# Optimization experiments

Hardware: AMD Instinct MI355X
Metric: run time of the kernel (lower is better)

## Reference

```python
"""Hybrid bidirectional encoder trunk: 4 layers of a Hymba-style parallel-head-group block.

Per layer (pre-RMSNorm, plain residual adds):
  x = x + 1/2 * SwiGLU_1(RMSNorm(x))                      (macaron half-step FFN, before mixing)
  h = RMSNorm(x); [v_pool | q | k | v] = h @ W_in          (ONE combined input projection)
     head group A (256 ch, 4 channel groups): multi-scale centred mean pooling (2/4/8/16) minus token,
                                              per-group linear map, per-channel scale
     head group B (768 ch, 12 heads x 64): partial-rotary dilated sliding-window attention, every head runs
                                              the (128,1),(512,4),(2048,16) branches, merged by softmax denominators
  x = x + concat(A, B) @ W_out                             (ONE output projection)
  x = x + 1/2 * SwiGLU_2(RMSNorm(x))                      (macaron half-step FFN, after mixing)
Final RMSNorm.

Inputs : x (BATCH, SEQ, D_MODEL) float32, positions (BATCH, SEQ) int32, per-layer stacked weights.
Output : (BATCH, SEQ, D_MODEL).
"""
import jax, jax.numpy as jnp
from jax import lax
import numpy as np

D_MODEL = 1024
BATCH = 8
SEQ = 2048
DEPTH = 4

MIX_WIDTH = D_MODEL
POOL_WIDTH = MIX_WIDTH // 4
POOL_WINDOWS = (2, 4, 8, 16)
POOL_GROUPS = len(POOL_WINDOWS)
POOL_GROUP_DIM = POOL_WIDTH // POOL_GROUPS
HEAD_DIM = 64
ATTN_WIDTH = MIX_WIDTH - POOL_WIDTH
N_HEADS = ATTN_WIDTH // HEAD_DIM
DILATED_PATTERNS = ((128, 1), (512, 4), (2048, 16))
ROPE_THETA = 500000.0
ROPE_DIM = HEAD_DIM // 4
D_FF = 2816
IN_PROJ_WIDTH = POOL_WIDTH + 3 * ATTN_WIDTH
NORM_EPS = 1e-6
MASK_VALUE = -1e30


def rmsnorm(x, g):
    xf = x.astype(jnp.float32)
    y = xf * lax.rsqrt(jnp.mean(xf * xf, axis=-1, keepdims=True) + NORM_EPS)
    return (y * g.astype(jnp.float32)).astype(x.dtype)


def swiglu(h, w_gate, w_up, w_down):
    return (jax.nn.silu(h @ w_gate) * (h @ w_up)) @ w_down


def rope_tables(positions):
    inv_freq = ROPE_THETA ** (-jnp.arange(0, ROPE_DIM, 2, dtype=jnp.float32) / ROPE_DIM)
    ang = positions.astype(jnp.float32)[..., None] * inv_freq
    return jnp.cos(ang)[:, :, None, :], jnp.sin(ang)[:, :, None, :]


def apply_partial_rope(t, cos, sin):
    tf = t.astype(jnp.float32)
    half = ROPE_DIM // 2
    t1, t2, rest = tf[..., :half], tf[..., half:ROPE_DIM], tf[..., ROPE_DIM:]
    rot = jnp.concatenate([t1 * cos - t2 * sin, t2 * cos + t1 * sin, rest], axis=-1)
    return rot.astype(t.dtype)


def multiscale_pool(v, pool_w, pool_scale):
    """v (B, S, POOL_WIDTH). Channel group g: centred mean over POOL_WINDOWS[g] positions
    (offsets -w/2 .. w/2-1, clipped at the borders, averaged over valid positions) minus the token,
    then per-group linear map and per-channel scale."""
    B, S, _ = v.shape
    vf = v.astype(jnp.float32).reshape(B, S, POOL_GROUPS, POOL_GROUP_DIM)
    cs = jnp.pad(lax.cumsum(vf, axis=1), ((0, 0), (1, 0), (0, 0), (0, 0)))
    pos = jnp.arange(S)
    means = []
    for g, w in enumerate(POOL_WINDOWS):
        lo = jnp.maximum(pos - w // 2, 0)
        hi = jnp.minimum(pos + w - 1 - w // 2, S - 1)
        cnt = (hi - lo + 1).astype(jnp.float32)
        means.append((cs[:, hi + 1, g] - cs[:, lo, g]) / cnt[None, :, None])
    pooled = jnp.stack(means, axis=2)
    diff = (pooled - vf).astype(v.dtype)
    y = jnp.einsum('bsgc,gcd->bsgd', diff, pool_w).reshape(B, S, POOL_WIDTH)
    return y * pool_scale


def dilated_branch(q, k, v, window, dilation):
    """Bidirectional dilated sliding window: query i attends to i + dilation*m, |m| <= window/(2*dilation).
    Keys are gathered by stride via the residue-class reshape (i = t*dilation + r), then a banded
    block sweep on the compressed sequence. Returns unnormalised numerator (B,S,H,Dh), row max (B,S,H),
    softmax denominator (B,S,H), all float32."""
    B, S, H, Dh = q.shape
    half = window // (2 * dilation)
    blk = half
    L = S // dilation
    nb = -(-L // blk)
    Lp = nb * blk

    def to_compressed(t):
        t = t.astype(jnp.float32).reshape(B, L, dilation, H, Dh)
        return jnp.pad(t, ((0, 0), (0, Lp - L), (0, 0), (0, 0), (0, 0)))

    def band(t):
        tp = jnp.pad(t, ((0, 0), (blk, blk), (0, 0), (0, 0), (0, 0)))
        tp = tp.reshape(B, nb + 2, blk, dilation, H, Dh)
        return jnp.concatenate([tp[:, :-2], tp[:, 1:-1], tp[:, 2:]], axis=2)

    qb = to_compressed(q).reshape(B, nb, blk, dilation, H, Dh)
    kb = band(to_compressed(k))
    vb = band(to_compressed(v))

    t_idx = jnp.arange(nb)[:, None] * blk + jnp.arange(blk)[None, :]
    j_idx = jnp.arange(nb)[:, None] * blk - blk + jnp.arange(3 * blk)[None, :]
    jj = j_idx[:, None, :]
    valid = (jnp.abs(jj - t_idx[:, :, None]) <= half) & (jj >= 0) & (jj < L)

    scale = 1.0 / np.sqrt(Dh)
    s = jnp.einsum('bnqrhd,bnkrhd->bnrhqk', qb, kb) * scale
    s = jnp.where(valid[None, :, None, None], s, MASK_VALUE)
    m = jnp.max(s, axis=-1, keepdims=True)
    p = jnp.exp(s - m)
    denom = jnp.sum(p, axis=-1)
    num = jnp.einsum('bnrhqk,bnkrhd->bnqrhd', p, vb)

    num = num.reshape(B, Lp, dilation, H, Dh)[:, :L].reshape(B, S, H, Dh)

    def stat_back(t):
        t = jnp.transpose(t, (0, 1, 4, 2, 3)).reshape(B, Lp, dilation, H)
        return t[:, :L].reshape(B, S, H)

    return num, stat_back(m[..., 0]), stat_back(denom)


def dilated_mixture_attention(q, k, v):
    """LongNet mixture of dilations: each head runs every (window, dilation) branch; branch outputs are
    combined with weights proportional to their softmax denominators (stable form via common max)."""
    branches = [dilated_branch(q, k, v, w, d) for (w, d) in DILATED_PATTERNS]
    m_all = jnp.stack([b[1] for b in branches], axis=0)
    wts = jnp.exp(m_all - jnp.max(m_all, axis=0, keepdims=True))
    num = sum(wts[i][..., None] * branches[i][0] for i in range(len(branches)))
    den = sum(wts[i] * branches[i][2] for i in range(len(branches)))
    return (num / den[..., None]).astype(q.dtype)


def setup_inputs(seed: int = 0) -> dict:
    key = jax.random.key(seed)
    ks = jax.random.split(key, 20)
    f32 = jnp.float32

    def normal(k, shape, fan_in):
        return jax.random.normal(k, shape, f32) * (fan_in ** -0.5)

    def gain(k, shape):
        return jnp.ones(shape, f32) + 0.02 * jax.random.normal(k, shape, f32)

    x = jax.random.normal(ks[0], (BATCH, SEQ, D_MODEL), f32)
    start = jax.random.randint(ks[1], (BATCH, 1), 0, 4096, dtype=jnp.int32)
    positions = start + jnp.arange(SEQ, dtype=jnp.int32)[None, :]
    return {
        "x": x,
        "positions": positions,
        "ffn1_norm": gain(ks[2], (DEPTH, D_MODEL)),
        "ffn1_w_gate": normal(ks[3], (DEPTH, D_MODEL, D_FF), D_MODEL),
        "ffn1_w_up": normal(ks[4], (DEPTH, D_MODEL, D_FF), D_MODEL),
        "ffn1_w_down": normal(ks[5], (DEPTH, D_FF, D_MODEL), D_FF),
        "mix_norm": gain(ks[6], (DEPTH, D_MODEL)),
        "w_in": normal(ks[7], (DEPTH, D_MODEL, IN_PROJ_WIDTH), D_MODEL),
        "pool_w": normal(ks[8], (DEPTH, POOL_GROUPS, POOL_GROUP_DIM, POOL_GROUP_DIM), POOL_GROUP_DIM),
        "pool_scale": gain(ks[9], (DEPTH, POOL_WIDTH)),
        "w_out": normal(ks[10], (DEPTH, MIX_WIDTH, D_MODEL), MIX_WIDTH),
        "ffn2_norm": gain(ks[11], (DEPTH, D_MODEL)),
        "ffn2_w_gate": normal(ks[12], (DEPTH, D_MODEL, D_FF), D_MODEL),
        "ffn2_w_up": normal(ks[13], (DEPTH, D_MODEL, D_FF), D_MODEL),
        "ffn2_w_down": normal(ks[14], (DEPTH, D_FF, D_MODEL), D_FF),
        "final_norm": gain(ks[15], (D_MODEL,)),
    }


def reference(x, positions, ffn1_norm, ffn1_w_gate, ffn1_w_up, ffn1_w_down, mix_norm, w_in,
              pool_w, pool_scale, w_out, ffn2_norm, ffn2_w_gate, ffn2_w_up, ffn2_w_down, final_norm):
    B, S, _ = x.shape
    cos, sin = rope_tables(positions)
    for l in range(DEPTH):
        x = x + 0.5 * swiglu(rmsnorm(x, ffn1_norm[l]), ffn1_w_gate[l], ffn1_w_up[l], ffn1_w_down[l])

        h = rmsnorm(x, mix_norm[l])
        proj = h @ w_in[l]
        v_pool = proj[..., :POOL_WIDTH]
        q = proj[..., POOL_WIDTH:POOL_WIDTH + ATTN_WIDTH].reshape(B, S, N_HEADS, HEAD_DIM)
        k = proj[..., POOL_WIDTH + ATTN_WIDTH:POOL_WIDTH + 2 * ATTN_WIDTH].reshape(B, S, N_HEADS, HEAD_DIM)
        v = proj[..., POOL_WIDTH + 2 * ATTN_WIDTH:].reshape(B, S, N_HEADS, HEAD_DIM)

        y_pool = multiscale_pool(v_pool, pool_w[l], pool_scale[l])
        q = apply_partial_rope(q, cos, sin)
        k = apply_partial_rope(k, cos, sin)
        y_attn = dilated_mixture_attention(q, k, v).reshape(B, S, ATTN_WIDTH)

        mixed = jnp.concatenate([y_pool.astype(x.dtype), y_attn.astype(x.dtype)], axis=-1)
        x = x + mixed @ w_out[l]

        x = x + 0.5 * swiglu(rmsnorm(x, ffn2_norm[l]), ffn2_w_gate[l], ffn2_w_up[l], ffn2_w_down[l])
    return rmsnorm(x, final_norm)
```

## Files before the change

kernel.hip:

```cpp
#include <hip/hip_runtime.h>
#include <hip/hip_cooperative_groups.h>
#include <cstdio>
#include <cstdint>
#include <cmath>
namespace cg = cooperative_groups;
namespace pg8 {
#define PG8_LAS __attribute__((address_space(3)))
typedef unsigned short bf16_t;
typedef short bf16x8 __attribute__((ext_vector_type(8)));
typedef float f32x4 __attribute__((ext_vector_type(4)));
typedef unsigned u32x4 __attribute__((ext_vector_type(4)));
constexpr int BM = 256, BK = 64, HALF = 128, HTB = HALF * BK * 2  , STAGE_BYTES = 8 * HTB, NXCD = 8, WGM = 8;

__host__ __device__ __forceinline__ int lds_byte(int r, int c) { const int st = (r >> 4) * 2 + (c >> 5), rr = r & 15, cc = c & 31, ob = rr * 64 + cc * 2; return st * 1024 + (ob ^ (((ob >> 9) & 1) << 5)); }
__host__ __device__ __forceinline__ void stage_rc(int b, int& R, int& C) { const int st = b / 1024, sb = b % 1024, swz = sb ^ (((sb >> 9) & 1) << 5); R = (st >> 1) * 16 + swz / 64; C = (st & 1) * 32 + (swz % 64) / 2; }
__host__ __device__ __forceinline__ int perm32(int rho) { const int n = rho >> 4, i = rho & 15; return 8 * (i >> 2) + 4 * n + (i & 3); }

struct Unit { int pm, pn, par, roff; };
struct Gemm { const bf16_t* A; const bf16_t* Bt; int M, N, K, nkt; };

struct StaticOrder {
    int nM, nN, nwg, G, c, imax;
    __host__ __device__ void init(int M, int N, int G_, int c_) { nM = M / BM; nN = N / BM; nwg = nM * nN; G = G_; c = c_; imax = 1 << 30; }
    __host__ __device__ void decode(long L, Unit& u) const {
// ... 137 lines not shown
#undef PG8_BAR
#undef PG8_SCHED
}
}

constexpr int DM = 1024, BATCH = 8, SEQ = 2048, DEPTH = 4, M = BATCH * SEQ;
constexpr int DFF = 2816, NGU = 2 * DFF, NIN = 2560, AW = 768, PWD = 256, NH = 12, HD = 64;
constexpr float NORM_EPS = 1e-6f;
constexpr float QSCALE = 0.125f * 1.4426950408889634f;

#define GAS __attribute__((address_space(1)))
#define LAS __attribute__((address_space(3)))
typedef unsigned short bf16_t;
typedef unsigned u32x4 __attribute__((ext_vector_type(4)));
typedef unsigned u32x2 __attribute__((ext_vector_type(2)));
typedef float f32x4 __attribute__((ext_vector_type(4)));
typedef float f32x16 __attribute__((ext_vector_type(16)));
typedef short bf16x8 __attribute__((ext_vector_type(8)));
typedef short s16x4 __attribute__((ext_vector_type(4)));

constexpr size_t MiB = 1u << 20;
constexpr size_t W_GU = (size_t)NGU * DM * 2, W_D = (size_t)DM * DFF * 2, W_IN = (size_t)NIN * DM * 2, W_OUT = (size_t)DM * DM * 2;
constexpr size_t LW_GU1 = 0, LW_D1 = LW_GU1 + W_GU, LW_IN = LW_D1 + W_D, LW_OUT = LW_IN + W_IN, LW_GU2 = LW_OUT + W_OUT, LW_D2 = LW_GU2 + W_GU, LW_SIZE = LW_D2 + W_D;
static_assert(LW_SIZE == 40 * MiB, "per-layer weight block");
constexpr size_t WS_W = 0;
constexpr size_t WS_XB = 160 * MiB;
constexpr size_t WS_A = 192 * MiB;
__host__ __device__ constexpr size_t off_q(int b) { return WS_A + (size_t)b * 8 * MiB; }
__host__ __device__ constexpr size_t off_vp(int b) { return WS_A + 4 * MiB + (size_t)b * 10 * MiB; }
__host__ __device__ constexpr size_t off_k(int b) { return WS_A + 5 * MiB + (size_t)b * 8 * MiB; }
__host__ __device__ constexpr size_t off_v(int b) { return WS_A + 8 * MiB + (size_t)b * 8 * MiB; }
__host__ __device__ constexpr size_t off_mix(int b) { return WS_A + (size_t)b * 7 * MiB; }
constexpr size_t WS_O = 280 * MiB;
constexpr size_t WS_STAT = 352 * MiB;
constexpr size_t WS_SSQ = 357 * MiB;
constexpr size_t WS_ROPE = 358 * MiB;
constexpr size_t WS_CTL = 359 * MiB, CTL_BYTES = 32768;
constexpr size_t WS_END = 360 * MiB;
static_assert((size_t)M * DFF * 2 <= 88 * MiB && (size_t)3 * M * NH * 2 * 4 <= 5 * MiB, "ws map");

struct Args {
    const float* x; const int* pos;
    const float *n1, *g1, *u1, *d1, *nm, *win, *pw, *ps, *wout, *n2, *g2, *u2, *d2, *nf;
    float* out; unsigned char* ws;
    float inv_freq[8];
    int never, pad;
};

namespace epi {
using pg8::Unit; using pg8::BM; using pg8::HALF;
__device__ __forceinline__ float rinv_of(const float* P, int row) {
    const f32x4* p = (const f32x4*)(P + (size_t)row * 16);
    const f32x4 a = p[0], b = p[1], c = p[2], d = p[3];
    const float s = ((a[0] + a[1]) + (a[2] + a[3])) + ((b[0] + b[1]) + (b[2] + b[3])) + ((c[0] + c[1]) + (c[2] + c[3])) + ((d[0] + d[1]) + (d[2] + d[3]));
    return __builtin_amdgcn_rsqf(s * (1.0f / DM) + NORM_EPS);
}
template <class Base> struct RinvOrder : Base {
    const float* P; LAS float* tab;
    __device__ __forceinline__ void a_ready(const Unit& u) const { int t = threadIdx.x; asm volatile("" : "+v"(t)); if (t < 256 - u.roff) tab[u.par * 256 + t] = rinv_of(P, u.pm * BM + u.roff + t); }
};
__device__ __forceinline__ float silu_mul(float g, float u) {
    const float e = __builtin_amdgcn_exp2f(-1.4426950408889634f * g);
    return g * __builtin_amdgcn_rcpf(1.0f + e) * u;
}
template <int NAI> struct EpiSwiGLU {
    static constexpr bool PERM = true, AFTER_DRAIN = false;
    bf16_t* O; const LAS float* tab;
    __device__ __forceinline__ void operator()(const f32x4 (&acc)[2][2][4][2], const Unit& u, int wr, int wc, int fr, int fq) const {
        const int row0 = u.pm * BM + u.roff + wr * 64 + fr, col0 = u.pn * HALF + wc * 32 + 8 * fq;
#pragma unroll
        for (int ai = 0; ai < NAI; ++ai)
#pragma unroll
            for (int m = 0; m < 4; ++m) {
                const int row = row0 + ai * HALF + m * 16; const float ri = tab[u.par * 256 + ai * HALF + wr * 64 + m * 16 + fr];
                const f32x4 g0 = acc[ai][0][m][0] * ri, g1 = acc[ai][0][m][1] * ri, u0 = acc[ai][1][m][0] * ri, u1 = acc[ai][1][m][1] * ri;
                u32x4 w;
                w.x = pg8::cvt_pk_bf16(silu_mul(g0[0], u0[0]), silu_mul(g0[1], u0[1])); w.y = pg8::cvt_pk_bf16(silu_mul(g0[2], u0[2]), silu_mul(g0[3], u0[3]));
                w.z = pg8::cvt_pk_bf16(silu_mul(g1[0], u1[0]), silu_mul(g1[1], u1[1])); w.w = pg8::cvt_pk_bf16(silu_mul(g1[2], u1[2]), silu_mul(g1[3], u1[3]));
                *(u32x4*)(O + (size_t)row * DFF + col0) = w;
                if (m & 1) asm volatile("" ::: "memory");
            }
    }
};
struct EpiResid {
    static constexpr bool PERM = true, AFTER_DRAIN = false;
    const float* Xin; float* X; bf16_t* XB; float* P; float scale;
    __device__ __forceinline__ void operator()(const f32x4 (&acc)[2][2][4][2], const Unit& u, int wr, int wc, int fr, int fq) const {
        const int row0 = u.pm * BM + wr * 64 + fr, col0 = u.pn * BM + wc * 32 + 8 * fq;
#pragma unroll
        for (int g2 = 0; g2 < 4; ++g2) {
            const int ai = g2 >> 1;
            f32x4 xa[2][2][2];
#pragma unroll
            for (int mm = 0; mm < 2; ++mm)
#pragma unroll
                for (int bj = 0; bj < 2; ++bj) { const float* xp = Xin + (size_t)(row0 + ai * HALF + ((g2 & 1) * 2 + mm) * 16) * DM + col0 + bj * HALF; xa[mm][bj][0] = *(const f32x4*)xp; xa[mm][bj][1] = *(const f32x4*)(xp + 4); }
#pragma unroll
            for (int mm = 0; mm < 2; ++mm) {
                const int m = (g2 & 1) * 2 + mm;
                const int row = row0 + ai * HALF + m * 16; float ss = 0.f;
#pragma unroll
                for (int bj = 0; bj < 2; ++bj) {
                    const f32x4 a = xa[mm][bj][0] + acc[ai][bj][m][0] * scale, b = xa[mm][bj][1] + acc[ai][bj][m][1] * scale;
                    float* xp = X + (size_t)row * DM + col0 + bj * HALF;
                    *(f32x4*)xp = a; *(f32x4*)(xp + 4) = b;
                    u32x4 w; w.x = pg8::cvt_pk_bf16(a[0], a[1]); w.y = pg8::cvt_pk_bf16(a[2], a[3]); w.z = pg8::cvt_pk_bf16(b[0], b[1]); w.w = pg8::cvt_pk_bf16(b[2], b[3]);
                    *(u32x4*)(XB + (size_t)row * DM + col0 + bj * HALF) = w;
                    ss += (a[0] * a[0] + a[1] * a[1]) + (a[2] * a[2] + a[3] * a[3]) + (b[0] * b[0] + b[1] * b[1]) + (b[2] * b[2] + b[3] * b[3]);
                }
                ss += __shfl_xor(ss, 16); ss += __shfl_xor(ss, 32);
                if (fq == 0) P[(size_t)row * 16 + u.pn * 4 + wc] = ss;
            }
            asm volatile("" ::: "memory");
        }
    }
};
template <int NAI> struct EpiProj {
    static constexpr bool PERM = true, AFTER_DRAIN = false;
    bf16_t *VP, *Q, *K, *V; const LAS float* tab; const float* CS;
    __device__ __forceinline__ void operator()(const f32x4 (&acc)[2][2][4][2], const Unit& u, int wr, int wc, int fr, int fq) const {
        const int pn = u.pn;
        bf16_t* dst; int ld, cb;
        if (pn == 0) { dst = VP; ld = PWD; cb = 0; } else if (pn < 4) { dst = Q; ld = AW; cb = (pn - 1) * 256; } else if (pn < 7) { dst = K; ld = AW; cb = (pn - 4) * 256; } else { dst = V; ld = AW; cb = (pn - 7) * 256; }
        const bool ropetile = (pn >= 1 && pn <= 6);
        const bool ropelane = ropetile && !(wc & 1) && (fq < 2);
        const float sgn = (fq == 0) ? -1.f : 1.f;
        const float qs = (pn >= 1 && pn < 4) ? QSCALE : 1.f;
        const int row0 = u.pm * BM + u.roff + wr * 64 + fr, col0 = cb + wc * 32 + 8 * fq;
#pragma unroll
        for (int ai = 0; ai < NAI; ++ai)
#pragma unroll
            for (int m = 0; m < 4; ++m) {
                const int row = row0 + ai * HALF + m * 16; const float ri = tab[u.par * 256 + ai * HALF + wr * 64 + m * 16 + fr];
                f32x4 c0 = {1.f, 1.f, 1.f, 1.f}, c1 = c0, s0 = {0.f, 0.f, 0.f, 0.f}, s1 = s0;
                if (ropelane) { const f32x4* cs = (const f32x4*)(CS + (size_t)row * 16); c0 = cs[0]; c1 = cs[1]; s0 = cs[2]; s1 = cs[3]; }
#pragma unroll
                for (int bj = 0; bj < 2; ++bj) {
                    f32x4 v0 = acc[ai][bj][m][0] * ri, v1 = acc[ai][bj][m][1] * ri;
                    if (ropetile) {
                        f32x4 p0, p1;
// ... 80 lines not shown
            if (t0 < 32) {
#pragma unroll
                for (int r = 0; r < 16; ++r) s[1][r] = -INFINITY;
            }
        }
        if (t0 + 96 > L) {
#pragma unroll
            for (int r = 0; r < 16; ++r) s[4][r] = -INFINITY;
            if (t0 + 64 > L) {
#pragma unroll
                for (int r = 0; r < 16; ++r) s[3][r] = -INFINITY;
            }
        }
    }
    float mx = s[2][0];
#pragma unroll
    for (int ht = 0; ht < 5; ++ht)
#pragma unroll
        for (int r = 0; r < 16; ++r) mx = fmaxf(mx, s[ht][r]);
    mx = fmaxf(mx, __shfl_xor(mx, 32));
    float lsum = 0.f;
#pragma unroll
    for (int ht = 0; ht < 5; ++ht)
#pragma unroll
        for (int r = 0; r < 16; ++r) { const float p = __builtin_amdgcn_exp2f(s[ht][r] - mx); s[ht][r] = p; lsum += p; }
    lsum += __shfl_xor(lsum, 32);
#pragma unroll
    for (int g = 0; g < 10; ++g) {
        const int ht = g >> 1, rb = (g & 1) * 8;
        pw[g].x = pg8::cvt_pk_bf16(s[ht][rb + 0], s[ht][rb + 1]); pw[g].y = pg8::cvt_pk_bf16(s[ht][rb + 2], s[ht][rb + 3]); pw[g].z = pg8::cvt_pk_bf16(s[ht][rb + 4], s[ht][rb + 5]); pw[g].w = pg8::cvt_pk_bf16(s[ht][rb + 6], s[ht][rb + 7]);
    }
    mx_o = mx; l_o = lsum;
}
__device__ __forceinline__ void compute_b(LAS unsigned char* lds, const UD& x, unsigned char* ws, int wid, int lane, const u32x4 (&pw)[10], float mx, float lsum) {
    const int r32 = lane & 31, hi = lane >> 5;
    int d, L, cls, t0, sbase; wave_geo(x, wid, d, L, cls, t0, sbase);
    const size_t tokb = (size_t)x.b * SEQ;
    const size_t qtok = tokb + (size_t)(t0 + r32) * d + cls;
    f32x16 o[2]; o[0] = f32x16{}; o[1] = f32x16{};
    const int vlane = ((lane >> 4) & 1) * 32 + (lane & 3) * 8 + (4 * hi + ((lane & 15) >> 2)) * 64;
#pragma unroll
    for (int g = 0; g < 10; ++g) {
        const bf16x8 pa = __builtin_bit_cast(bf16x8, pw[g]);
#pragma unroll
        for (int d0 = 0; d0 < 2; ++d0) {
            const LAS unsigned char* vp = lds + L_V + d0 * VDS + (sbase + 16 * g) * 64 + vlane;
            const s16x4 lo = vtr(vp), hh = vtr(vp + 512);
            const bf16x8 vf = (bf16x8){lo[0], lo[1], lo[2], lo[3], hh[0], hh[1], hh[2], hh[3]};
            o[d0] = __builtin_amdgcn_mfma_f32_32x32x16_bf16(pa, vf, o[d0], 0, 0, 0);
        }
    }
    LAS float* wsf = (LAS float*)(lds + L_WS + wid * 256);
    LAS bf16_t* stg = (LAS bf16_t*)(lds + L_OST + wid * 4096);
    if (hi == 0) {
        wsf[r32] = lsum;
        float* st = (float*)(ws + WS_STAT) + (((size_t)x.br * M + qtok) * NH + x.h) * 2; st[0] = mx; st[1] = lsum;
    }
    asm volatile("s_waitcnt lgkmcnt(0)" ::: "memory");
#pragma unroll
    for (int r = 0; r < 16; ++r) {
        const int qrow = crow(r, hi); const float rl = __builtin_amdgcn_rcpf(wsf[qrow]);
        const unsigned a = pg8::cvt_pk_bf16(o[0][r] * rl, o[1][r] * rl);
        stg[qrow * 64 + r32] = (bf16_t)(a & 0xffffu); stg[qrow * 64 + 32 + r32] = (bf16_t)(a >> 16);
    }
    asm volatile("s_waitcnt lgkmcnt(0)" ::: "memory");
    bf16_t* Ob = (bf16_t*)(ws + WS_O) + (size_t)x.br * M * AW;
#pragma unroll
    for (int i = 0; i < 4; ++i) {
        const int row = i * 8 + (lane >> 3), ch = lane & 7;
        const u32x4 v = *(const LAS u32x4*)(stg + row * 64 + ch * 8);
        *(u32x4*)(Ob + (tokb + (size_t)(t0 + row) * d + cls) * AW + x.h * HD + ch * 8) = v;
    }
}
__device__ __forceinline__ void phase(LAS unsigned char* lds, unsigned char* ws, int first, int step, int limit) {
    int tid_ = threadIdx.x; asm volatile("" : "+v"(tid_));
    const int tid = tid_, lane = tid & 63; const int wid = __builtin_amdgcn_readfirstlane(tid >> 6);
    if (first >= limit) return;
    u32x4 val[14];
    load_kv(val, decode(first), ws, tid);
    for (int uid = first; uid < limit; uid += step) {
        const UD x = decode(uid);
        bf16x8 qr[4]; load_q(qr, x, ws, wid, lane & 31, lane >> 5);
        store_kv(lds, val, tid);
        __syncthreads();
        u32x4 pw[10]; float mx, lsum;
        compute_a(lds, x, qr, wid, lane, pw, mx, lsum);
        if (uid + step < limit) load_kv(val, decode(uid + step), ws, tid);
        compute_b(lds, x, ws, wid, lane, pw, mx, lsum);
        __syncthreads();
    }
}
}

__device__ __forceinline__ float bf2f(unsigned short h) { return __uint_as_float((unsigned)h << 16); }
__device__ __forceinline__ float wave_sum(float v) {
#pragma unroll
    for (int o = 1; o < 64; o <<= 1) v += __shfl_xor(v, o);
    return v;
}
__device__ __forceinline__ unsigned f2bf(float f) { unsigned u = __float_as_uint(f); return (u + 0x7fffu + ((u >> 16) & 1u)) >> 16; }
__device__ __forceinline__ unsigned pk2(float lo, float hi) { return f2bf(lo) | (f2bf(hi) << 16); }

struct TrItem { const float* W; const float* gain; bf16_t* WT; int N, k0, n0, ldw, drow0; };
__device__ __forceinline__ void tr_load(f32x4 (&v)[16], const TrItem& t, int lane) {
    const int kr = lane >> 4, nc = 4 * (lane & 15);
#pragma unroll
    for (int i = 0; i < 16; ++i) v[i] = *(const f32x4*)(t.W + (size_t)(t.k0 + 4 * i + kr) * t.N + t.n0 + nc);
}
__device__ __forceinline__ void tr_finish(const f32x4 (&v)[16], const TrItem& t, LAS float* scr, int lane) {
    const int kr = lane >> 4, nc = 4 * (lane & 15);
#pragma unroll
    for (int i = 0; i < 16; ++i) { const int kk = 4 * i + kr; const float gg = t.gain ? t.gain[t.k0 + kk] : 1.f; LAS float* s = scr + kk * 65 + nc;
        s[0] = v[i][0] * gg; s[1] = v[i][1] * gg; s[2] = v[i][2] * gg; s[3] = v[i][3] * gg; }
    asm volatile("s_waitcnt lgkmcnt(0)" ::: "memory");
    const int c = lane & 7;
#pragma unroll
    for (int j = 0; j < 8; ++j) { const int n = (lane >> 3) + 8 * j; const LAS float* s = scr + (8 * c) * 65 + n;
        u32x4 o; o.x = pk2(s[0 * 65], s[1 * 65]); o.y = pk2(s[2 * 65], s[3 * 65]); o.z = pk2(s[4 * 65], s[5 * 65]); o.w = pk2(s[6 * 65], s[7 * 65]);
        *(u32x4*)(t.WT + (size_t)(t.drow0 + n) * t.ldw + t.k0 + 8 * c) = o; }
    asm volatile("s_waitcnt lgkmcnt(0)" ::: "memory");
}
// ... 56 lines not shown
    }
    bf16_t* XB = (bf16_t*)(ws + WS_XB); float* P = (float*)(ws + WS_SSQ); float* CS = (float*)(ws + WS_ROPE);
    for (int mp = gw; mp < M; mp += 2 * NGW) {
        f32x4 v[2][4];
#pragma unroll
        for (int q = 0; q < 2; ++q) { const int m = (mp + q * NGW < M) ? mp + q * NGW : mp; const f32x4* xr = (const f32x4*)(a.x + (size_t)m * DM) + lane;
#pragma unroll
            for (int j = 0; j < 4; ++j) v[q][j] = xr[64 * j]; }
#pragma unroll
        for (int q = 0; q < 2; ++q) {
            const int m = (mp + q * NGW < M) ? mp + q * NGW : mp;
            u32x2* xb = (u32x2*)(XB + (size_t)m * DM) + lane;
            float s = 0.f;
#pragma unroll
            for (int j = 0; j < 4; ++j) { const f32x4 x4 = v[q][j]; s += (x4[0] * x4[0] + x4[1] * x4[1]) + (x4[2] * x4[2] + x4[3] * x4[3]);
                u32x2 w; w.x = pk2(x4[0], x4[1]); w.y = pk2(x4[2], x4[3]); xb[64 * j] = w; }
            s = wave_sum(s);
            if (lane < 16) P[(size_t)m * 16 + lane] = (lane == 0) ? s : 0.f;
            if (lane < 8) {
                const float ang = (float)a.pos[m] * a.inv_freq[lane];
                double rev = (double)ang * 0.15915494309189535; rev -= floor(rev);
                const float fr = (float)rev;
                CS[(size_t)m * 16 + lane] = __builtin_amdgcn_cosf(fr); CS[(size_t)m * 16 + 8 + lane] = __builtin_amdgcn_sinf(fr);
            }
        }
    }
}

__device__ __forceinline__ void combine_phase(const Args& a, int wv0, int nwv, int tok0, int ntok) {
    int tid_ = threadIdx.x; asm volatile("" : "+v"(tid_));
    const int tid = tid_, lane = tid & 63, wave = __builtin_amdgcn_readfirstlane(tid >> 6);
    const int gw = wv0 + wave, NGW = nwv;
    unsigned char* ws = a.ws;
    const bf16_t* __restrict__ O = (const bf16_t*)(ws + WS_O); const float* __restrict__ ST = (const float*)(ws + WS_STAT);
    const int g = lane >> 4, hw = 1 << g;
    for (int tokp = tok0 + gw; tokp < tok0 + ntok; tokp += 2 * NGW) {
        u32x2 vv[2][16], me[2]; int cnt[2]; float mm[2][2][3], ll[2][2][3]; u32x4 ov[2][2][3];
#pragma unroll
        for (int q = 0; q < 2; ++q) {
            const int tok = (tokp + q * NGW < tok0 + ntok) ? tokp + q * NGW : tokp;
            const int bb = tok >> 11, s = tok & (SEQ - 1);
            const bf16_t* base = (const bf16_t*)(ws + off_vp(bb)) + (size_t)(tok - s) * PWD + 4 * lane;
            cnt[q] = 0;
#pragma unroll
            for (int jj = 0; jj < 16; ++jj) { const int j = s - hw + jj; const bool ok = (jj < 2 * hw) && (j >= 0) && (j < SEQ);
                vv[q][jj] = (u32x2){0u, 0u}; if (ok) vv[q][jj] = *(const u32x2*)(base + (size_t)j * PWD); cnt[q] += ok ? 1 : 0; }
            me[q] = *(const u32x2*)(base + (size_t)s * PWD);
#pragma unroll
            for (int it = 0; it < 2; ++it) {
                const int chunk = (it * 64 + lane < 96) ? it * 64 + lane : 95, h = chunk >> 3;
#pragma unroll
                for (int i = 0; i < 3; ++i) { const float* st = ST + (((size_t)i * M + tok) * NH + h) * 2; mm[q][it][i] = st[0]; ll[q][it][i] = st[1]; ov[q][it][i] = *(const u32x4*)(O + ((size_t)i * M + tok) * AW + chunk * 8); }
            }
        }
#pragma unroll
        for (int q = 0; q < 2; ++q) {
            const int tok = (tokp + q * NGW < tok0 + ntok) ? tokp + q * NGW : tokp;
            bf16_t* MIX = (bf16_t*)(ws + off_mix(tok >> 11));
            float s0 = 0.f, s1 = 0.f, s2 = 0.f, s3 = 0.f;
#pragma unroll
            for (int jj = 0; jj < 16; ++jj) { s0 += __uint_as_float(vv[q][jj].x << 16); s1 += __uint_as_float(vv[q][jj].x & 0xffff0000u); s2 += __uint_as_float(vv[q][jj].y << 16); s3 += __uint_as_float(vv[q][jj].y & 0xffff0000u); }
            const float rc = 1.0f / (float)cnt[q];
            u32x2 w2; w2.x = pk2(s0 * rc - __uint_as_float(me[q].x << 16), s1 * rc - __uint_as_float(me[q].x & 0xffff0000u)); w2.y = pk2(s2 * rc - __uint_as_float(me[q].y << 16), s3 * rc - __uint_as_float(me[q].y & 0xffff0000u));
            *(u32x2*)(MIX + (size_t)tok * DM + 4 * lane) = w2;
#pragma unroll
            for (int it = 0; it < 2; ++it) {
                const int chunk = it * 64 + lane;
                float mxx = fmaxf(fmaxf(mm[q][it][0], mm[q][it][1]), mm[q][it][2]);
                float wgt[3], den = 0.f;
#pragma unroll
                for (int i = 0; i < 3; ++i) { wgt[i] = __builtin_amdgcn_exp2f(mm[q][it][i] - mxx) * ll[q][it][i]; den += wgt[i]; }
                const float rd = 1.0f / den;
                float acc[8] = {0.f, 0.f, 0.f, 0.f, 0.f, 0.f, 0.f, 0.f};
#pragma unroll
                for (int i = 0; i < 3; ++i) { const u32x4 v = ov[q][it][i]; const float wi = wgt[i] * rd;
                    acc[0] += wi * __uint_as_float(v.x << 16); acc[1] += wi * __uint_as_float(v.x & 0xffff0000u); acc[2] += wi * __uint_as_float(v.y << 16); acc[3] += wi * __uint_as_float(v.y & 0xffff0000u);
                    acc[4] += wi * __uint_as_float(v.z << 16); acc[5] += wi * __uint_as_float(v.z & 0xffff0000u); acc[6] += wi * __uint_as_float(v.w << 16); acc[7] += wi * __uint_as_float(v.w & 0xffff0000u); }
                u32x4 w; w.x = pk2(acc[0], acc[1]); w.y = pk2(acc[2], acc[3]); w.z = pk2(acc[4], acc[5]); w.w = pk2(acc[6], acc[7]);
                if (chunk < 96) *(u32x4*)(MIX + (size_t)tok * DM + PWD + chunk * 8) = w;
            }
        }
    }
}

__device__ __forceinline__ void final_norm(const Args& a, int wv0, int nwv, int tok0, int ntok) {
    const int tid = threadIdx.x, lane = tid & 63, wave = __builtin_amdgcn_readfirstlane(tid >> 6);
    const int gw = wv0 + wave, NGW = nwv;
    const f32x4* gr = (const f32x4*)a.nf + lane;
    for (int mp = tok0 + gw; mp < tok0 + ntok; mp += 2 * NGW) {
        f32x4 v[2][4];
#pragma unroll
        for (int q = 0; q < 2; ++q) { const int m = (mp + q * NGW < tok0 + ntok) ? mp + q * NGW : mp; const f32x4* xr = (const f32x4*)(a.out + (size_t)m * DM) + lane;
#pragma unroll
            for (int j = 0; j < 4; ++j) v[q][j] = xr[64 * j]; }
        float ri[2];
#pragma unroll
        for (int q = 0; q < 2; ++q) { float s = 0.f;
#pragma unroll
            for (int j = 0; j < 4; ++j) s += (v[q][j][0] * v[q][j][0] + v[q][j][1] * v[q][j][1]) + (v[q][j][2] * v[q][j][2] + v[q][j][3] * v[q][j][3]);
            ri[q] = 1.0f / sqrtf(wave_sum(s) * (1.0f / DM) + NORM_EPS); }
#pragma unroll
        for (int q = 0; q < 2; ++q) { if (q == 1 && mp + NGW >= tok0 + ntok) break; const int m = mp + q * NGW; f32x4* xr = (f32x4*)(a.out + (size_t)m * DM) + lane;
#pragma unroll
            for (int j = 0; j < 4; ++j) xr[64 * j] = v[q][j] * ri[q] * gr[64 * j]; }
    }
}

#define XB_TMO      128
#define XB_XCNT(j)  (256  + 64 * (j))
#define XB_XSUB(j)  (1280 + 64 * (j))
#define XB_XGEN(j)  (2304 + 64 * (j))
#define XB_TOP      3328
#define XB_TOPGEN   3392
#define XCD_BAR_WORDS 3456
#define XB_SPIN_CAP (1u << 18)

__device__ __forceinline__ unsigned xb_ld(unsigned* p)              { return __hip_atomic_load(p, __ATOMIC_RELAXED, __HIP_MEMORY_SCOPE_AGENT); }
__device__ __forceinline__ unsigned xb_add(unsigned* p, unsigned v) { return __hip_atomic_fetch_add(p, v, __ATOMIC_RELAXED, __HIP_MEMORY_SCOPE_AGENT); }
__device__ __forceinline__ unsigned xb_xcc_id() { return (unsigned)__builtin_amdgcn_s_getreg((3 << 11) | 20) & 0xFu; }
#define XB_SPIN(cond, bar) do { unsigned _sp = 0; while (cond) { __builtin_amdgcn_s_sleep(1); \
    if ((++_sp & 255u) == 0u) { if (xb_ld(&(bar)[XB_TMO])) break; if (_sp > XB_SPIN_CAP) { atomicAdd(&(bar)[XB_TMO], 1u); break; } } } } while (0)

struct XcdBarrier {
    unsigned* bar; unsigned x;
    volatile LAS unsigned* st;
};

__device__ __forceinline__ XcdBarrier xcd_barrier_post(unsigned* bar, volatile LAS unsigned* st) {
    XcdBarrier b; b.bar = bar; b.x = xb_xcc_id(); b.st = st;
    if (threadIdx.x == 0) (void)xb_add(&bar[XB_XCNT(b.x)], 1u);
    return b;
}
// ... 69 lines not shown
    LAS float* RT = (LAS float*)(lds + 149760);
    volatile LAS unsigned* BST = (volatile LAS unsigned*)(lds + 149760 + 2048);
    const unsigned xcc = xb_xcc_id();
    if (threadIdx.x == 0) { BST[0] = 0u; BST[1] = 0u; BST[2] = xb_add(&ctl[XL_RANK(xcc)], 1u); BST[3] = 0u; }
    __syncthreads();
    const XcdBarrier bar = xcd_barrier_post(ctl, BST);
    if (a.never) grid.sync();
    prologue(a, lds, vcu0, G);
    xcd_barrier(bar);
    if (threadIdx.x == 0) {
        bool ok = (G == 256);
        for (unsigned j = 0; j < 16; ++j) { const unsigned cnt = xb_ld(&ctl[XB_XCNT(j)]); ok = ok && (cnt == (j < 8 ? 32u : 0u)); }
        BST[3] = (ok && xb_ld(&ctl[XB_TMO]) == 0u) ? 1u : 0u;
    }
    __syncthreads();
    const bool local = BST[3] != 0u;
    const int rank = (int)BST[2];
    const int bx = local ? rank * 8 + (int)xcc : (int)blockIdx.x;
    const int wv0 = local ? rank * 8 : vcu0 * 8, nwv = local ? 256 : G * 8, tok0 = local ? (int)xcc * SEQ : 0, ntok = local ? SEQ : M;
#define SEAM() do { if (local) local_barrier(ctl, xcc); else xcd_barrier(bar); } while (0)
    for (int st = 0; st < 3 * DEPTH; ++st) {
        const int l = st / 3, kind = st % 3;
        unsigned char* wl = ws + WS_W + (size_t)l * LW_SIZE;
        asm volatile("" : "+s"(wl));
        if (kind != 1) {
            const bf16_t* Wgu = (const bf16_t*)(wl + (kind ? LW_GU2 : LW_GU1)); const bf16_t* Wd = (const bf16_t*)(wl + (kind ? LW_D2 : LW_D1));
            { pg8::Gemm g{XB, Wgu, M, NGU, DM}; epi::RinvOrder<pg8::StaticOrder> S; S.init(M, NGU, G, bx); S.P = P; S.tab = RT;
              const int nfull = S.nwg / G; const bool split = false && (S.nwg - nfull * G) * 2 == G && (G % 16 == 0);
              if (split) S.imax = nfull;
              { epi::EpiSwiGLU<2> E{ACT, RT}; pg8::gemm_phase<epi::EpiSwiGLU<2>, epi::RinvOrder<pg8::StaticOrder>, true, true>(lds, g, S, E); }
              if (split) { epi::RinvOrder<pg8::HalfOrder> H; H.init(M, NGU, G, bx); H.nfull = nfull; H.P = P; H.tab = RT; epi::EpiSwiGLU<1> E{ACT, RT};
                pg8::gemm_phase<epi::EpiSwiGLU<1>, epi::RinvOrder<pg8::HalfOrder>, true, true, true>(lds, g, H, E); } }
            SEAM();
            { pg8::Gemm g{ACT, Wd, M, DM, DFF}; pg8::StaticOrder S; S.init(M, DM, G, bx); epi::EpiResid E{st == 0 ? a.x : a.out, a.out, XB, P, 0.5f};
              pg8::gemm_phase<epi::EpiResid, pg8::StaticOrder, true, true>(lds, g, S, E); }
            SEAM();
        } else {
            { pg8::Gemm g{XB, (const bf16_t*)(wl + LW_IN), M, NIN, DM}; epi::RinvOrder<pg8::StaticOrder> S; S.init(M, NIN, G, bx); S.P = P; S.tab = RT; const int bb = bx & 7;
              const int nfull = S.nwg / G; const bool split = false && (S.nwg - nfull * G) * 2 == G && (G % 16 == 0);
              if (split) S.imax = nfull;
              bf16_t* vp_ = (bf16_t*)(ws + off_vp(bb)); bf16_t* q_ = (bf16_t*)(ws + off_q(bb)); bf16_t* k_ = (bf16_t*)(ws + off_k(bb)); bf16_t* v_ = (bf16_t*)(ws + off_v(bb));
              { epi::EpiProj<2> E{vp_, q_, k_, v_, RT, CS}; pg8::gemm_phase<epi::EpiProj<2>, epi::RinvOrder<pg8::StaticOrder>, true, true>(lds, g, S, E); }
              if (split) { epi::RinvOrder<pg8::HalfOrder> H; H.init(M, NIN, G, bx); H.nfull = nfull; H.P = P; H.tab = RT; epi::EpiProj<1> E{vp_, q_, k_, v_, RT, CS};
                pg8::gemm_phase<epi::EpiProj<1>, epi::RinvOrder<pg8::HalfOrder>, true, true, true>(lds, g, H, E); } }
            SEAM();
            if (local) att::phase(lds, ws, (int)xcc * NH * 24 + rank, 32, ((int)xcc + 1) * NH * 24); else att::phase(lds, ws, bx, G, BATCH * NH * 24);
            SEAM();
            combine_phase(a, wv0, nwv, tok0, ntok);
            SEAM();
            { pg8::Gemm g{(const bf16_t*)(ws + off_mix(bx & 7)), (const bf16_t*)(wl + LW_OUT), M, DM, DM}; pg8::StaticOrder S; S.init(M, DM, G, bx); epi::EpiResid E{a.out, a.out, XB, P, 1.0f};
              pg8::gemm_phase<epi::EpiResid, pg8::StaticOrder, true, true>(lds, g, S, E); }
            SEAM();
        }
    }
    final_norm(a, wv0, nwv, tok0, ntok);
}

extern "C" void kernel_launch(void* const* d_in, const int* in_sizes, int n_in, void* d_out, int out_size, void* d_ws, size_t ws_size, hipStream_t stream) {
    static int grid = 0;
    if (grid == 0) {
        if (n_in != 16 || in_sizes[0] != M * DM || out_size != M * DM || ws_size < WS_END) { fprintf(stderr, "kernel_launch: unexpected shapes (n_in %d in0 %d out %d ws %zu)\n", n_in, n_in > 0 ? in_sizes[0] : -1, out_size, ws_size); grid = -1; return; }
        int dev = 0, cus = 0, per_cu = 0;
        if (hipGetDevice(&dev) != hipSuccess || hipDeviceGetAttribute(&cus, hipDeviceAttributeMultiprocessorCount, dev) != hipSuccess) { grid = -1; return; }
        if (hipFuncSetAttribute((const void*)fwd, hipFuncAttributeMaxDynamicSharedMemorySize, LDS_BYTES) != hipSuccess) { fprintf(stderr, "kernel_launch: hipFuncSetAttribute failed\n"); grid = -1; return; }
        if (hipOccupancyMaxActiveBlocksPerMultiprocessor(&per_cu, (const void*)fwd, 512, LDS_BYTES) != hipSuccess || per_cu < 1) fprintf(stderr, "kernel_launch: occupancy query says %d\n", per_cu);
        (void)hipGetLastError();
        grid = cus;
    }
    if (grid < 0) return;
    if (hipMemsetAsync((char*)d_ws + WS_CTL, 0, CTL_BYTES, stream) != hipSuccess) { fprintf(stderr, "kernel_launch: memset failed\n"); return; }
    Args a{};
    a.x = (const float*)d_in[0]; a.pos = (const int*)d_in[1];
    a.n1 = (const float*)d_in[2]; a.g1 = (const float*)d_in[3]; a.u1 = (const float*)d_in[4]; a.d1 = (const float*)d_in[5];
    a.nm = (const float*)d_in[6]; a.win = (const float*)d_in[7]; a.pw = (const float*)d_in[8]; a.ps = (const float*)d_in[9]; a.wout = (const float*)d_in[10];
    a.n2 = (const float*)d_in[11]; a.g2 = (const float*)d_in[12]; a.u2 = (const float*)d_in[13]; a.d2 = (const float*)d_in[14]; a.nf = (const float*)d_in[15];
    a.out = (float*)d_out; a.ws = (unsigned char*)d_ws;
    for (int i = 0; i < 8; ++i) a.inv_freq[i] = (float)pow(500000.0, -(double)i / 8.0);
    void* args[] = {&a};
    hipError_t e = hipLaunchCooperativeKernel((const void*)fwd, dim3(grid), dim3(512), args, LDS_BYTES, stream);
    if (e != hipSuccess) fprintf(stderr, "cooperative launch failed: %s (grid %d)\n", hipGetErrorString(e), grid);
}
```

Baseline: 3.311 ms.

## Store residual stream as bf16 hi/lo pair instead of fp32 plus bf16 copy

The residual epilogue no longer writes a separate fp32 residual and bf16 copy. It writes a bf16 high part, which doubles as the GEMM input, plus a bf16 low residual, and later reconstructs fp32 from the two. The final norm and residual reads use the split form, and the third attention branch output is staged in the output buffer to free workspace. This cuts residual write traffic from 6 to 4 bytes per element and the read from 4 to 4 bytes. The hi+lo split is slightly lossy compared with fp32 (about 16 mantissa bits), and reusing the output buffer as scratch adds aliasing risk.

```diff
diff --git a/kernel.hip b/kernel.hip
--- a/kernel.hip
+++ b/kernel.hip
@@ -193,11 +193,13 @@
 __host__ __device__ constexpr size_t off_v(int b) { return WS_A + 8 * MiB + (size_t)b * 8 * MiB; }
 __host__ __device__ constexpr size_t off_mix(int b) { return WS_A + (size_t)b * 7 * MiB; }
 constexpr size_t WS_O = 280 * MiB;
-constexpr size_t WS_STAT = 352 * MiB;
-constexpr size_t WS_SSQ = 357 * MiB;
-constexpr size_t WS_ROPE = 358 * MiB;
-constexpr size_t WS_CTL = 359 * MiB, CTL_BYTES = 32768;
-constexpr size_t WS_END = 360 * MiB;
+constexpr size_t WS_XL = 328 * MiB;
+constexpr size_t WS_STAT = 360 * MiB;
+constexpr size_t WS_SSQ = 365 * MiB;
+constexpr size_t WS_ROPE = 366 * MiB;
+constexpr size_t WS_CTL = 367 * MiB, CTL_BYTES = 32768;
+constexpr size_t WS_END = 368 * MiB;
+__device__ __forceinline__ bf16_t* o_base(unsigned char* ws, unsigned char* dout, int br, int b) { return br < 2 ? (bf16_t*)(ws + WS_O) + (size_t)br * M * AW : (bf16_t*)(dout + (size_t)b * 5 * MiB); }
 static_assert((size_t)M * DFF * 2 <= 88 * MiB && (size_t)3 * M * NH * 2 * 4 <= 5 * MiB, "ws map");
 
 struct Args {
@@ -245,17 +247,31 @@
 };
 struct EpiResid {
     static constexpr bool PERM = true, AFTER_DRAIN = false;
-    const float* Xin; float* X; bf16_t* XB; float* P; float scale;
+    const float* X0; bf16_t* XH; bf16_t* XL; float* P; float scale;
     __device__ __forceinline__ void operator()(const f32x4 (&acc)[2][2][4][2], const Unit& u, int wr, int wc, int fr, int fq) const {
         const int row0 = u.pm * BM + wr * 64 + fr, col0 = u.pn * BM + wc * 32 + 8 * fq;
 #pragma unroll
         for (int g2 = 0; g2 < 4; ++g2) {
             const int ai = g2 >> 1;
             f32x4 xa[2][2][2];
-#pragma unroll
-            for (int mm = 0; mm < 2; ++mm)
-#pragma unroll
-                for (int bj = 0; bj < 2; ++bj) { const float* xp = Xin + (size_t)(row0 + ai * HALF + ((g2 & 1) * 2 + mm) * 16) * DM + col0 + bj * HALF; xa[mm][bj][0] = *(const f32x4*)xp; xa[mm][bj][1] = *(const f32x4*)(xp + 4); }
+            if (X0) {
+#pragma unroll
+                for (int mm = 0; mm < 2; ++mm)
+#pragma unroll
+                    for (int bj = 0; bj < 2; ++bj) { const float* xp = X0 + (size_t)(row0 + ai * HALF + ((g2 & 1) * 2 + mm) * 16) * DM + col0 + bj * HALF; xa[mm][bj][0] = *(const f32x4*)xp; xa[mm][bj][1] = *(const f32x4*)(xp + 4); }
+            } else {
+                u32x4 hh[2][2], ll[2][2];
+#pragma unroll
+                for (int mm = 0; mm < 2; ++mm)
+#pragma unroll
+                    for (int bj = 0; bj < 2; ++bj) { const size_t off = (size_t)(row0 + ai * HALF + ((g2 & 1) * 2 + mm) * 16) * DM + col0 + bj * HALF; hh[mm][bj] = *(const u32x4*)(XH + off); ll[mm][bj] = *(const u32x4*)(XL + off); }
+#pragma unroll
+                for (int mm = 0; mm < 2; ++mm)
+#pragma unroll
+                    for (int bj = 0; bj < 2; ++bj) { const u32x4 h = hh[mm][bj], l = ll[mm][bj];
+                        xa[mm][bj][0] = (f32x4){__uint_as_float(h.x << 16) + __uint_as_float(l.x << 16), __uint_as_float(h.x & 0xffff0000u) + __uint_as_float(l.x & 0xffff0000u), __uint_as_float(h.y << 16) + __uint_as_float(l.y << 16), __uint_as_float(h.y & 0xffff0000u) + __uint_as_float(l.y & 0xffff0000u)};
+                        xa[mm][bj][1] = (f32x4){__uint_as_float(h.z << 16) + __uint_as_float(l.z << 16), __uint_as_float(h.z & 0xffff0000u) + __uint_as_float(l.z & 0xffff0000u), __uint_as_float(h.w << 16) + __uint_as_float(l.w << 16), __uint_as_float(h.w & 0xffff0000u) + __uint_as_float(l.w & 0xffff0000u)}; }
+            }
 #pragma unroll
             for (int mm = 0; mm < 2; ++mm) {
                 const int m = (g2 & 1) * 2 + mm;
@@ -263,10 +279,12 @@
 #pragma unroll
                 for (int bj = 0; bj < 2; ++bj) {
                     const f32x4 a = xa[mm][bj][0] + acc[ai][bj][m][0] * scale, b = xa[mm][bj][1] + acc[ai][bj][m][1] * scale;
-                    float* xp = X + (size_t)row * DM + col0 + bj * HALF;
-                    *(f32x4*)xp = a; *(f32x4*)(xp + 4) = b;
                     u32x4 w; w.x = pg8::cvt_pk_bf16(a[0], a[1]); w.y = pg8::cvt_pk_bf16(a[2], a[3]); w.z = pg8::cvt_pk_bf16(b[0], b[1]); w.w = pg8::cvt_pk_bf16(b[2], b[3]);
-                    *(u32x4*)(XB + (size_t)row * DM + col0 + bj * HALF) = w;
+                    u32x4 wl;
+                    wl.x = pg8::cvt_pk_bf16(a[0] - __uint_as_float(w.x << 16), a[1] - __uint_as_float(w.x & 0xffff0000u)); wl.y = pg8::cvt_pk_bf16(a[2] - __uint_as_float(w.y << 16), a[3] - __uint_as_float(w.y & 0xffff0000u));
+                    wl.z = pg8::cvt_pk_bf16(b[0] - __uint_as_float(w.z << 16), b[1] - __uint_as_float(w.z & 0xffff0000u)); wl.w = pg8::cvt_pk_bf16(b[2] - __uint_as_float(w.w << 16), b[3] - __uint_as_float(w.w & 0xffff0000u));
+                    const size_t off = (size_t)row * DM + col0 + bj * HALF;
+                    *(u32x4*)(XH + off) = w; *(u32x4*)(XL + off) = wl;
                     ss += (a[0] * a[0] + a[1] * a[1]) + (a[2] * a[2] + a[3] * a[3]) + (b[0] * b[0] + b[1] * b[1]) + (b[2] * b[2] + b[3] * b[3]);
                 }
                 ss += __shfl_xor(ss, 16); ss += __shfl_xor(ss, 32);
@@ -413,7 +431,7 @@
     }
     mx_o = mx; l_o = lsum;
 }
-__device__ __forceinline__ void compute_b(LAS unsigned char* lds, const UD& x, unsigned char* ws, int wid, int lane, const u32x4 (&pw)[10], float mx, float lsum) {
+__device__ __forceinline__ void compute_b(LAS unsigned char* lds, const UD& x, unsigned char* ws, unsigned char* dout, int wid, int lane, const u32x4 (&pw)[10], float mx, float lsum) {
     const int r32 = lane & 31, hi = lane >> 5;
     int d, L, cls, t0, sbase; wave_geo(x, wid, d, L, cls, t0, sbase);
     const size_t tokb = (size_t)x.b * SEQ;
@@ -445,7 +463,7 @@
         stg[qrow * 64 + r32] = (bf16_t)(a & 0xffffu); stg[qrow * 64 + 32 + r32] = (bf16_t)(a >> 16);
     }
     asm volatile("s_waitcnt lgkmcnt(0)" ::: "memory");
-    bf16_t* Ob = (bf16_t*)(ws + WS_O) + (size_t)x.br * M * AW;
+    bf16_t* Ob = o_base(ws, dout, x.br, x.b);
 #pragma unroll
     for (int i = 0; i < 4; ++i) {
         const int row = i * 8 + (lane >> 3), ch = lane & 7;
@@ -453,7 +471,7 @@
         *(u32x4*)(Ob + (tokb + (size_t)(t0 + row) * d + cls) * AW + x.h * HD + ch * 8) = v;
     }
 }
-__device__ __forceinline__ void phase(LAS unsigned char* lds, unsigned char* ws, int first, int step, int limit) {
+__device__ __forceinline__ void phase(LAS unsigned char* lds, unsigned char* ws, unsigned char* dout, int first, int step, int limit) {
     int tid_ = threadIdx.x; asm volatile("" : "+v"(tid_));
     const int tid = tid_, lane = tid & 63; const int wid = __builtin_amdgcn_readfirstlane(tid >> 6);
     if (first >= limit) return;
@@ -467,7 +485,7 @@
         u32x4 pw[10]; float mx, lsum;
         compute_a(lds, x, qr, wid, lane, pw, mx, lsum);
         if (uid + step < limit) load_kv(val, decode(uid + step), ws, tid);
-        compute_b(lds, x, ws, wid, lane, pw, mx, lsum);
+        compute_b(lds, x, ws, dout, wid, lane, pw, mx, lsum);
         __syncthreads();
     }
 }
@@ -590,7 +608,7 @@
     const int tid = tid_, lane = tid & 63, wave = __builtin_amdgcn_readfirstlane(tid >> 6);
     const int gw = wv0 + wave, NGW = nwv;
     unsigned char* ws = a.ws;
-    const bf16_t* __restrict__ O = (const bf16_t*)(ws + WS_O); const float* __restrict__ ST = (const float*)(ws + WS_STAT);
+    const float* __restrict__ ST = (const float*)(ws + WS_STAT);
     const int g = lane >> 4, hw = 1 << g;
     for (int tokp = tok0 + gw; tokp < tok0 + ntok; tokp += 2 * NGW) {
         u32x2 vv[2][16], me[2]; int cnt[2]; float mm[2][2][3], ll[2][2][3]; u32x4 ov[2][2][3];
@@ -608,7 +626,7 @@
             for (int it = 0; it < 2; ++it) {
                 const int chunk = (it * 64 + lane < 96) ? it * 64 + lane : 95, h = chunk >> 3;
 #pragma unroll
-                for (int i = 0; i < 3; ++i) { const float* st = ST + (((size_t)i * M + tok) * NH + h) * 2; mm[q][it][i] = st[0]; ll[q][it][i] = st[1]; ov[q][it][i] = *(const u32x4*)(O + ((size_t)i * M + tok) * AW + chunk * 8); }
+                for (int i = 0; i < 3; ++i) { const float* st = ST + (((size_t)i * M + tok) * NH + h) * 2; mm[q][it][i] = st[0]; ll[q][it][i] = st[1]; ov[q][it][i] = *(const u32x4*)(o_base(ws, (unsigned char*)a.out, i, bb) + (size_t)tok * AW + chunk * 8); }
             }
         }
 #pragma unroll
@@ -645,17 +663,20 @@
     const int tid = threadIdx.x, lane = tid & 63, wave = __builtin_amdgcn_readfirstlane(tid >> 6);
     const int gw = wv0 + wave, NGW = nwv;
     const f32x4* gr = (const f32x4*)a.nf + lane;
+    const bf16_t* XH = (const bf16_t*)(a.ws + WS_XB); const bf16_t* XL = (const bf16_t*)(a.ws + WS_XL);
     for (int mp = tok0 + gw; mp < tok0 + ntok; mp += 2 * NGW) {
-        f32x4 v[2][4];
-#pragma unroll
-        for (int q = 0; q < 2; ++q) { const int m = (mp + q * NGW < tok0 + ntok) ? mp + q * NGW : mp; const f32x4* xr = (const f32x4*)(a.out + (size_t)m * DM) + lane;
-#pragma unroll
-            for (int j = 0; j < 4; ++j) v[q][j] = xr[64 * j]; }
-        float ri[2];
+        u32x2 hh[2][4], ll[2][4];
+#pragma unroll
+        for (int q = 0; q < 2; ++q) { const int m = (mp + q * NGW < tok0 + ntok) ? mp + q * NGW : mp; const u32x2* ph = (const u32x2*)(XH + (size_t)m * DM) + lane; const u32x2* pl = (const u32x2*)(XL + (size_t)m * DM) + lane;
+#pragma unroll
+            for (int j = 0; j < 4; ++j) { hh[q][j] = ph[64 * j]; ll[q][j] = pl[64 * j]; } }
+        f32x4 v[2][4]; float ri[2];
 #pragma unroll
         for (int q = 0; q < 2; ++q) { float s = 0.f;
 #pragma unroll
-            for (int j = 0; j < 4; ++j) s += (v[q][j][0] * v[q][j][0] + v[q][j][1] * v[q][j][1]) + (v[q][j][2] * v[q][j][2] + v[q][j][3] * v[q][j][3]);
+            for (int j = 0; j < 4; ++j) { const u32x2 h = hh[q][j], l = ll[q][j];
+                v[q][j] = (f32x4){__uint_as_float(h.x << 16) + __uint_as_float(l.x << 16), __uint_as_float(h.x & 0xffff0000u) + __uint_as_float(l.x & 0xffff0000u), __uint_as_float(h.y << 16) + __uint_as_float(l.y << 16), __uint_as_float(h.y & 0xffff0000u) + __uint_as_float(l.y & 0xffff0000u)};
+                s += (v[q][j][0] * v[q][j][0] + v[q][j][1] * v[q][j][1]) + (v[q][j][2] * v[q][j][2] + v[q][j][3] * v[q][j][3]); }
             ri[q] = 1.0f / sqrtf(wave_sum(s) * (1.0f / DM) + NORM_EPS); }
 #pragma unroll
         for (int q = 0; q < 2; ++q) { if (q == 1 && mp + NGW >= tok0 + ntok) break; const int m = mp + q * NGW; f32x4* xr = (f32x4*)(a.out + (size_t)m * DM) + lane;
@@ -791,7 +812,7 @@
               if (split) { epi::RinvOrder<pg8::HalfOrder> H; H.init(M, NGU, G, bx); H.nfull = nfull; H.P = P; H.tab = RT; epi::EpiSwiGLU<1> E{ACT, RT};
                 pg8::gemm_phase<epi::EpiSwiGLU<1>, epi::RinvOrder<pg8::HalfOrder>, true, true, true>(lds, g, H, E); } }
             SEAM();
-            { pg8::Gemm g{ACT, Wd, M, DM, DFF}; pg8::StaticOrder S; S.init(M, DM, G, bx); epi::EpiResid E{st == 0 ? a.x : a.out, a.out, XB, P, 0.5f};
+            { pg8::Gemm g{ACT, Wd, M, DM, DFF}; pg8::StaticOrder S; S.init(M, DM, G, bx); epi::EpiResid E{st == 0 ? a.x : nullptr, XB, (bf16_t*)(ws + WS_XL), P, 0.5f};
               pg8::gemm_phase<epi::EpiResid, pg8::StaticOrder, true, true>(lds, g, S, E); }
             SEAM();
         } else {
@@ -803,11 +824,11 @@
               if (split) { epi::RinvOrder<pg8::HalfOrder> H; H.init(M, NIN, G, bx); H.nfull = nfull; H.P = P; H.tab = RT; epi::EpiProj<1> E{vp_, q_, k_, v_, RT, CS};
                 pg8::gemm_phase<epi::EpiProj<1>, epi::RinvOrder<pg8::HalfOrder>, true, true, true>(lds, g, H, E); } }
             SEAM();
-            if (local) att::phase(lds, ws, (int)xcc * NH * 24 + rank, 32, ((int)xcc + 1) * NH * 24); else att::phase(lds, ws, bx, G, BATCH * NH * 24);
+            if (local) att::phase(lds, ws, (unsigned char*)a.out, (int)xcc * NH * 24 + rank, 32, ((int)xcc + 1) * NH * 24); else att::phase(lds, ws, (unsigned char*)a.out, bx, G, BATCH * NH * 24);
             SEAM();
             combine_phase(a, wv0, nwv, tok0, ntok);
             SEAM();
-            { pg8::Gemm g{(const bf16_t*)(ws + off_mix(bx & 7)), (const bf16_t*)(wl + LW_OUT), M, DM, DM}; pg8::StaticOrder S; S.init(M, DM, G, bx); epi::EpiResid E{a.out, a.out, XB, P, 1.0f};
+            { pg8::Gemm g{(const bf16_t*)(ws + off_mix(bx & 7)), (const bf16_t*)(wl + LW_OUT), M, DM, DM}; pg8::StaticOrder S; S.init(M, DM, G, bx); epi::EpiResid E{nullptr, XB, (bf16_t*)(ws + WS_XL), P, 1.0f};
               pg8::gemm_phase<epi::EpiResid, pg8::StaticOrder, true, true>(lds, g, S, E); }
             SEAM();
         }
```

After: 3.294 ms. Within noise of the previous version (-0.5%).
